# Performance work log

Measured on AMD Instinct MI355X. Metric: run time of the kernel, lower is better.

The kernel has to match this reference:

```python
import jax, jax.numpy as jnp
from jax import lax

D_MODEL = 1024
BATCH = 16
SEQ = 2048
DEPTH = 2
DEC_BATCH = 16
DEC_SEQ = 4096

DN_ALPHA = (2 * DEPTH) ** 0.25
DN_BETA = (8 * DEPTH) ** -0.25
LN_EPS = 1e-5
RMS_EPS = 1e-6

MLA_HEADS = 8
MLA_Q_RANK = 768
MLA_KV_RANK = 256
MLA_NOPE = 64
MLA_ROPE = 32
MLA_V = 64
ROPE_BASE = 10000.0
Q_BLOCK = 128

GLA_HEADS = 4
GLA_DK = 64
GLA_DV = 128
GLA_GATE_RANK = 16
GLA_TAU = 16.0
GLA_CHUNK = 64

AB_WIDTHS = (MLA_Q_RANK, MLA_KV_RANK, MLA_ROPE,
             GLA_HEADS * GLA_DK, GLA_HEADS * GLA_DK, GLA_HEADS * GLA_DV, GLA_HEADS * GLA_DV,
             GLA_GATE_RANK, GLA_GATE_RANK)
AB_IN = sum(AB_WIDTHS)
AB_OUT = MLA_HEADS * MLA_V + GLA_HEADS * GLA_DV

SGU_CHUNK = 128
SGU_HIDDEN = 6 * D_MODEL
SGU_HALF = SGU_HIDDEN // 2
SGU_GROUPS = 8
SGU_GROUP_DIM = SGU_HALF // SGU_GROUPS

FFN_HIDDEN = 2816


def layer_norm(x, g, b):
    xf = x.astype(jnp.float32)
    mu = jnp.mean(xf, axis=-1, keepdims=True)
    var = jnp.mean(jnp.square(xf - mu), axis=-1, keepdims=True)
    return ((xf - mu) * lax.rsqrt(var + LN_EPS) * g.astype(jnp.float32) + b.astype(jnp.float32)).astype(x.dtype)


def rms_norm(x, g):
    xf = x.astype(jnp.float32)
    ms = jnp.mean(jnp.square(xf), axis=-1, keepdims=True)
    return (xf * lax.rsqrt(ms + RMS_EPS) * g.astype(jnp.float32)).astype(x.dtype)


def split_cols(t, widths):
    out, start = [], 0
    for w in widths:
        out.append(t[..., start:start + w])
        start += w
    return out


def swiglu(h, w_gu, w_down):
    gate, up = jnp.split(h @ w_gu, 2, axis=-1)
    return (jax.nn.silu(gate) * up) @ w_down


def rope_tables(seq, dtype):
    inv_freq = 1.0 / (ROPE_BASE ** (jnp.arange(0, MLA_ROPE, 2, dtype=jnp.float32) / MLA_ROPE))
    ang = jnp.arange(seq, dtype=jnp.float32)[:, None] * inv_freq[None, :]
    return jnp.cos(ang).astype(dtype), jnp.sin(ang).astype(dtype)


def apply_rope(x, cos, sin):
    x1, x2 = jnp.split(x, 2, axis=-1)
    return jnp.concatenate([x1 * cos - x2 * sin, x1 * sin + x2 * cos], axis=-1)


def mla_attention(c_q, c_kv, k_r, q_norm, w_uq, kv_norm, w_ukv):
    B, S, _ = c_q.shape
    H = MLA_HEADS
    q = (rms_norm(c_q, q_norm) @ w_uq).reshape(B, S, H, MLA_NOPE + MLA_ROPE)
    kv = (rms_norm(c_kv, kv_norm) @ w_ukv).reshape(B, S, H, MLA_NOPE + MLA_V)
    q_nope, q_rope = q[..., :MLA_NOPE], q[..., MLA_NOPE:]
    k_nope, v = kv[..., :MLA_NOPE], kv[..., MLA_NOPE:]
    cos, sin = rope_tables(S, q.dtype)
    q_rope = apply_rope(q_rope, cos[:, None, :], sin[:, None, :])
    k_rope = apply_rope(k_r, cos, sin)
    scale = (MLA_NOPE + MLA_ROPE) ** -0.5
    nb = S // Q_BLOCK
    qn_b = jnp.moveaxis(q_nope.reshape(B, nb, Q_BLOCK, H, MLA_NOPE), 1, 0)
    qr_b = jnp.moveaxis(q_rope.reshape(B, nb, Q_BLOCK, H, MLA_ROPE), 1, 0)

    def block(args):
        qn, qr = args
        s = (jnp.einsum('bqhd,bkhd->bhqk', qn, k_nope)
             + jnp.einsum('bqhr,bkr->bhqk', qr, k_rope))
        p = jax.nn.softmax(s.astype(jnp.float32) * scale, axis=-1).astype(v.dtype)
        return jnp.einsum('bhqk,bkhd->bqhd', p, v)

    o = lax.map(block, (qn_b, qr_b))
    return jnp.moveaxis(o, 0, 1).reshape(B, S, H * MLA_V)


def gla_chunked(q, k, v, log_a, strict):
    B, S, H, DK = q.shape
    DV = v.shape[-1]
    C = GLA_CHUNK
    n = S // C
    q, k, log_a = (t.reshape(B, n, C, H, DK) for t in (q, k, log_a))
    v = v.reshape(B, n, C, H, DV)
    b = lax.cumsum(log_a, axis=2)
    b_last = b[:, :, -1:]
    q_in = q * jnp.exp(b)
    k_in = k * jnp.exp(-b)
    k_st = k * jnp.exp(b_last - b)
    mask = jnp.tril(jnp.ones((C, C), dtype=bool), k=-1 if strict else 0)
    att = jnp.where(mask, jnp.einsum('bnthd,bnshd->bnhts', q_in, k_in), 0.0)
    o_intra = jnp.einsum('bnhts,bnshe->bnthe', att, v)
    d_state = jnp.einsum('bnshd,bnshe->bnhde', k_st, v)
    decay = jnp.exp(b_last[:, :, 0])

    def step(state, inp):
        ds, dec = inp
        return dec[..., None] * state + ds, state

    s0 = jnp.zeros((B, H, DK, DV), dtype=q.dtype)
    _, s_before = lax.scan(step, s0, (jnp.moveaxis(d_state, 1, 0), jnp.moveaxis(decay, 1, 0)))
    s_before = jnp.moveaxis(s_before, 0, 1)
    o_inter = jnp.einsum('bnthd,bnhde->bnthe', q_in, s_before)
    return (o_intra + o_inter).reshape(B, S, H, DV)


def gla_bidirectional(q, k, v, r, z_f, z_b, w_gate_f, b_gate_f, w_gate_b, b_gate_b, norm_g):
    B, S, _ = q.shape
    H = GLA_HEADS
    f32 = jnp.float32
    qf = q.astype(f32).reshape(B, S, H, GLA_DK) * (GLA_DK ** -0.5)
    kf = k.astype(f32).reshape(B, S, H, GLA_DK)
    vf = v.astype(f32).reshape(B, S, H, GLA_DV)
    la_f = (jax.nn.log_sigmoid((z_f @ w_gate_f + b_gate_f).astype(f32)) / GLA_TAU).reshape(B, S, H, GLA_DK)
    la_b = (jax.nn.log_sigmoid((z_b @ w_gate_b + b_gate_b).astype(f32)) / GLA_TAU).reshape(B, S, H, GLA_DK)
    flip = lambda t: jnp.flip(t, axis=1)
    o_fwd = gla_chunked(qf, kf, vf, la_f, strict=False)
    o_bwd = flip(gla_chunked(flip(qf), flip(kf), flip(vf), flip(la_b), strict=True))
    o = rms_norm(o_fwd + o_bwd, norm_g)
    return o.reshape(B, S, H * GLA_DV).astype(r.dtype) * jax.nn.silu(r)


def mixer_ab(h, w_in, mla_q_norm, mla_w_uq, mla_kv_norm, mla_w_ukv,
             gla_w_gate_f, gla_b_gate_f, gla_w_gate_b, gla_b_gate_b, gla_norm, w_out):
    c_q, c_kv, k_r, q, k, v, r, z_f, z_b = split_cols(h @ w_in, AB_WIDTHS)
    o_a = mla_attention(c_q, c_kv, k_r, mla_q_norm, mla_w_uq, mla_kv_norm, mla_w_ukv)
    o_b = gla_bidirectional(q, k, v, r, z_f, z_b, gla_w_gate_f, gla_b_gate_f,
                            gla_w_gate_b, gla_b_gate_b, gla_norm)
    return jnp.concatenate([o_a, o_b], axis=-1) @ w_out


def mixer_c(h, w_in, ln_g, ln_b, w_s, b_s, w_out):
    B, S, _ = h.shape
    n = S // SGU_CHUNK
    u, v = jnp.split(jax.nn.gelu(h @ w_in, approximate=False), 2, axis=-1)
    v = layer_norm(v, ln_g, ln_b).reshape(B, n, SGU_CHUNK, SGU_GROUPS, SGU_GROUP_DIM)
    v = jnp.einsum('gts,bnsgc->bntgc', w_s, v) + jnp.transpose(b_s)[None, None, :, :, None]
    return (u * v.reshape(B, S, SGU_HALF)) @ w_out


def post_norm(x, f, g, b):
    return layer_norm(DN_ALPHA * x + f, g, b)


def layer_even(x, ffa_gu, ffa_down, ln1_g, ln1_b, w_in, mla_q_norm, mla_w_uq, mla_kv_norm,
               mla_w_ukv, gla_w_gate_f, gla_b_gate_f, gla_w_gate_b, gla_b_gate_b, gla_norm, w_out,
               ln2_g, ln2_b, ffb_gu, ffb_down, ln3_g, ln3_b):
    x = post_norm(x, 0.5 * swiglu(x, ffa_gu, ffa_down), ln1_g, ln1_b)
    x = post_norm(x, mixer_ab(x, w_in, mla_q_norm, mla_w_uq, mla_kv_norm, mla_w_ukv,
                              gla_w_gate_f, gla_b_gate_f, gla_w_gate_b, gla_b_gate_b,
                              gla_norm, w_out), ln2_g, ln2_b)
    return post_norm(x, 0.5 * swiglu(x, ffb_gu, ffb_down), ln3_g, ln3_b)


def layer_odd(x, ffa_gu, ffa_down, ln1_g, ln1_b, sgu_w_in, sgu_ln_g, sgu_ln_b, sgu_w_s, sgu_b_s,
              sgu_w_out, ln2_g, ln2_b, ffb_gu, ffb_down, ln3_g, ln3_b):
    x = post_norm(x, 0.5 * swiglu(x, ffa_gu, ffa_down), ln1_g, ln1_b)
    x = post_norm(x, mixer_c(x, sgu_w_in, sgu_ln_g, sgu_ln_b, sgu_w_s, sgu_b_s, sgu_w_out), ln2_g, ln2_b)
    return post_norm(x, 0.5 * swiglu(x, ffb_gu, ffb_down), ln3_g, ln3_b)


def _dense(key, fan_in, fan_out, scale=1.0):
    return jax.random.normal(key, (fan_in, fan_out), jnp.float32) * (scale * fan_in ** -0.5)


def _gain(key, shape):
    return 1.0 + 0.02 * jax.random.normal(key, shape, jnp.float32)


def _bias(key, shape, scale=0.02):
    return scale * jax.random.normal(key, shape, jnp.float32)


def setup_inputs(seed: int = 0) -> dict:
    key = jax.random.key(seed)
    ks = iter(jax.random.split(key, 64))
    d = D_MODEL
    inp = {}
    inp['x_prompt'] = jax.random.normal(next(ks), (BATCH, SEQ, d), jnp.float32)
    inp['x_sample'] = jax.random.normal(next(ks), (DEC_BATCH, DEC_SEQ, d), jnp.float32)
    inp['l0_ffa_w_gu'] = _dense(next(ks), d, 2 * FFN_HIDDEN)
    inp['l0_ffa_w_down'] = _dense(next(ks), FFN_HIDDEN, d, DN_BETA)
    inp['l0_ln1_g'] = _gain(next(ks), (d,))
    inp['l0_ln1_b'] = _bias(next(ks), (d,))
    inp['l0_w_in'] = _dense(next(ks), d, AB_IN)
    inp['l0_mla_q_norm'] = _gain(next(ks), (MLA_Q_RANK,))
    inp['l0_mla_w_uq'] = _dense(next(ks), MLA_Q_RANK, MLA_HEADS * (MLA_NOPE + MLA_ROPE))
    inp['l0_mla_kv_norm'] = _gain(next(ks), (MLA_KV_RANK,))
    inp['l0_mla_w_ukv'] = _dense(next(ks), MLA_KV_RANK, MLA_HEADS * (MLA_NOPE + MLA_V))
    inp['l0_gla_w_gate_f'] = _dense(next(ks), GLA_GATE_RANK, GLA_HEADS * GLA_DK)
    inp['l0_gla_b_gate_f'] = _bias(next(ks), (GLA_HEADS * GLA_DK,), 0.1)
    inp['l0_gla_w_gate_b'] = _dense(next(ks), GLA_GATE_RANK, GLA_HEADS * GLA_DK)
    inp['l0_gla_b_gate_b'] = _bias(next(ks), (GLA_HEADS * GLA_DK,), 0.1)
    inp['l0_gla_norm'] = _gain(next(ks), (GLA_DV,))
    inp['l0_w_out'] = _dense(next(ks), AB_OUT, d, DN_BETA)
    inp['l0_ln2_g'] = _gain(next(ks), (d,))
    inp['l0_ln2_b'] = _bias(next(ks), (d,))
    inp['l0_ffb_w_gu'] = _dense(next(ks), d, 2 * FFN_HIDDEN)
    inp['l0_ffb_w_down'] = _dense(next(ks), FFN_HIDDEN, d, DN_BETA)
    inp['l0_ln3_g'] = _gain(next(ks), (d,))
    inp['l0_ln3_b'] = _bias(next(ks), (d,))
    inp['l1_ffa_w_gu'] = _dense(next(ks), d, 2 * FFN_HIDDEN)
    inp['l1_ffa_w_down'] = _dense(next(ks), FFN_HIDDEN, d, DN_BETA)
    inp['l1_ln1_g'] = _gain(next(ks), (d,))
    inp['l1_ln1_b'] = _bias(next(ks), (d,))
    inp['l1_sgu_w_in'] = _dense(next(ks), d, SGU_HIDDEN)
    inp['l1_sgu_ln_g'] = _gain(next(ks), (SGU_HALF,))
    inp['l1_sgu_ln_b'] = _bias(next(ks), (SGU_HALF,))
    inp['l1_sgu_w_s'] = jax.random.normal(next(ks), (SGU_GROUPS, SGU_CHUNK, SGU_CHUNK), jnp.float32) * (SGU_CHUNK ** -0.5)
    inp['l1_sgu_b_s'] = _gain(next(ks), (SGU_GROUPS, SGU_CHUNK))
    inp['l1_sgu_w_out'] = _dense(next(ks), SGU_HALF, d, DN_BETA)
    inp['l1_ln2_g'] = _gain(next(ks), (d,))
# ... rest of the reference not shown
```

## Files before the change

### kernel.hip

```cpp
#include <hip/hip_runtime.h>
#include <hip/hip_cooperative_groups.h>
#include <cstdio>
namespace cg = cooperative_groups;

#define LAS __attribute__((address_space(3)))
typedef unsigned short bf16_t;
typedef short bf16x8 __attribute__((ext_vector_type(8)));
typedef float f32x4 __attribute__((ext_vector_type(4)));
typedef float f32x2 __attribute__((ext_vector_type(2)));
typedef unsigned u32x4 __attribute__((ext_vector_type(4)));
typedef unsigned u32x2 __attribute__((ext_vector_type(2)));

#ifndef PM
#define PM 0xFFFF
#endif
#ifndef DUP
#define DUP 0
#endif
constexpr int MTOK = 98304, NPROMPT = 32768, DM = 1024, FH = 2816, LDP = 2624, SH = 3072;
constexpr size_t MiB = 1048576;
constexpr size_t WS_FFN = 0;
constexpr size_t WS_WIN = 66 * MiB;
constexpr size_t WS_UQ = WS_WIN + 5767168;
constexpr size_t WS_UKN = WS_UQ + 1179648;
// ... 136 lines not shown
                for (int m = 0; m < 4; ++m)
#pragma unroll
                    for (int n = 0; n < 2; ++n) acc[a][b][m][n] = (f32x4){0.f, 0.f, 0.f, 0.f};
        cur = nxt; cA = nA; cB = nB; ++ui;
    }
    PG8_WAIT_V(0);
    if (wr == 0) PG8_BAR;
    PG8_BAR;
#undef PG8_SA
#undef PG8_SB
#undef PG8_STAGE
#undef PG8_LDA
#undef PG8_LDB
#undef PG8_MMA
#undef PG8_WAIT_V
#undef PG8_WAIT_L
#undef PG8_BAR
#undef PG8_SCHED
}
}
using pg8::Unit;
typedef f32x4 AccT[2][2][4][2];

struct EpiSwiglu {
    static constexpr bool PERM = true; bf16_t* H;
    __device__ __forceinline__ void operator()(const AccT& acc, const Unit& u, int wr, int wc, int fr, int fq) const {
        const int row0 = u.pm * 256 + wr * 64 + fr, col0 = u.pn * 128 + wc * 32 + 8 * fq;
#pragma unroll
        for (int ai = 0; ai < 2; ++ai)
#pragma unroll
            for (int m = 0; m < 4; ++m) { const f32x4 g0 = acc[ai][0][m][0], g1 = acc[ai][0][m][1], u0 = acc[ai][1][m][0], u1 = acc[ai][1][m][1];
                u32x4 w; w.x = pk(silu(g0[0]) * u0[0], silu(g0[1]) * u0[1]); w.y = pk(silu(g0[2]) * u0[2], silu(g0[3]) * u0[3]);
                w.z = pk(silu(g1[0]) * u1[0], silu(g1[1]) * u1[1]); w.w = pk(silu(g1[2]) * u1[2], silu(g1[3]) * u1[3]);
                *(u32x4*)(H + (size_t)(row0 + ai * 128 + m * 16) * FH + col0) = w; }
    }
};
struct EpiPre {
    static constexpr bool PERM = false; const bf16_t* XB; float* PRE; float cs;
    __device__ __forceinline__ void operator()(const AccT& acc, const Unit& u, int wr, int wc, int fr, int fq) const {
        const int row0 = u.pm * 256 + wr * 64 + fr, col0 = u.pn * 256 + wc * 32 + 4 * fq;
#pragma unroll
        for (int ai = 0; ai < 2; ++ai)
#pragma unroll
            for (int m = 0; m < 4; ++m) { const size_t ro = (size_t)(row0 + ai * 128 + m * 16) * DM + col0;
#pragma unroll
                for (int bj = 0; bj < 2; ++bj)
#pragma unroll
                    for (int n = 0; n < 2; ++n) { const u32x2 xw = *(const u32x2*)(XB + ro + bj * 128 + n * 16); const f32x4 a = acc[ai][bj][m][n];
                        f32x4 o; o[0] = 1.41421356237f * bflo(xw.x) + cs * a[0]; o[1] = 1.41421356237f * bfhi(xw.x) + cs * a[1]; o[2] = 1.41421356237f * bflo(xw.y) + cs * a[2]; o[3] = 1.41421356237f * bfhi(xw.y) + cs * a[3];
                        *(f32x4*)(PRE + ro + bj * 128 + n * 16) = o; } }
    }
};
struct EpiLn {
    static constexpr bool PERM = true; bf16_t* XB; float* X32; bool res32, last; const float* G; const float* B; float cs; unsigned long long* SLOT; unsigned* CNT;
    __device__ __forceinline__ void operator()(AccT& acc, const Unit& u, int wr, int wc, int fr, int fq) const {
        const int row0 = u.pm * 256 + wr * 64 + fr, col0 = u.pn * 256 + wc * 32 + 8 * fq; const float AL = 1.41421356237f;
#pragma unroll
        for (int h2 = 0; h2 < 4; ++h2) { const int ai = h2 >> 1, mb = (h2 & 1) * 2;
            f32x4 xr[2][2][2];
            if (res32) {
#pragma unroll
                for (int mm = 0; mm < 2; ++mm)
#pragma unroll
                    for (int bj = 0; bj < 2; ++bj) { const float* xp = X32 + (size_t)(row0 + ai * 128 + (mb + mm) * 16) * DM + col0 + bj * 128; xr[mm][bj][0] = *(const f32x4*)xp; xr[mm][bj][1] = *(const f32x4*)(xp + 4); }
            } else {
#pragma unroll
                for (int mm = 0; mm < 2; ++mm)
#pragma unroll
                    for (int bj = 0; bj < 2; ++bj) { const u32x4 x = *(const u32x4*)(XB + (size_t)(row0 + ai * 128 + (mb + mm) * 16) * DM + col0 + bj * 128);
                        xr[mm][bj][0] = (f32x4){bflo(x.x), bfhi(x.x), bflo(x.y), bfhi(x.y)}; xr[mm][bj][1] = (f32x4){bflo(x.z), bfhi(x.z), bflo(x.w), bfhi(x.w)}; }
            }
#pragma unroll
            for (int mm = 0; mm < 2; ++mm) { const int m = mb + mm; const int row = row0 + ai * 128 + m * 16; float s1 = 0.f, s2 = 0.f;
#pragma unroll
                for (int bj = 0; bj < 2; ++bj) { const f32x4 v0 = xr[mm][bj][0] * AL + acc[ai][bj][m][0] * cs, v1 = xr[mm][bj][1] * AL + acc[ai][bj][m][1] * cs;
                    acc[ai][bj][m][0] = v0; acc[ai][bj][m][1] = v1;
                    s1 += ((v0[0] + v0[1]) + (v0[2] + v0[3])) + ((v1[0] + v1[1]) + (v1[2] + v1[3]));
                    s2 += (v0[0] * v0[0] + v0[1] * v0[1]) + (v0[2] * v0[2] + v0[3] * v0[3]) + (v1[0] * v1[0] + v1[1] * v1[1]) + (v1[2] * v1[2] + v1[3] * v1[3]); }
                s1 += __shfl_xor(s1, 16); s1 += __shfl_xor(s1, 32); s2 += __shfl_xor(s2, 16); s2 += __shfl_xor(s2, 32);
                if (fq == 0) __hip_atomic_store(SLOT + (size_t)row * 16 + u.pn * 4 + wc, ((unsigned long long)__float_as_uint(s2) << 32) | (unsigned long long)__float_as_uint(s1), __ATOMIC_RELAXED, __HIP_MEMORY_SCOPE_AGENT); }
            asm volatile("" ::: "memory");
        }
        asm volatile("s_waitcnt vmcnt(0)" ::: "memory");
        unsigned* cnt = CNT + ((size_t)u.pm * 2 + wr) * 16;
        if ((fr | fq) == 0) __hip_atomic_fetch_add(cnt, 1u, __ATOMIC_RELAXED, __HIP_MEMORY_SCOPE_AGENT);
        while ((unsigned)__builtin_amdgcn_readfirstlane((int)__hip_atomic_load(cnt, __ATOMIC_RELAXED, __HIP_MEMORY_SCOPE_AGENT)) < 16u) __builtin_amdgcn_s_sleep(1);
        __builtin_amdgcn_fence(__ATOMIC_ACQUIRE, "workgroup"); asm volatile("" ::: "memory");
        f32x4 gv[2][2], bv[2][2];
#pragma unroll
        for (int bt = 0; bt < 3; ++bt) { const int rb = bt * 3, nr = bt == 2 ? 2 : 3;
            unsigned long long sw[3][4];
#pragma unroll
            for (int k = 0; k < 3; ++k) if (k < nr) { const int r8 = rb + k; const unsigned long long* sp = SLOT + (size_t)(row0 + (r8 >> 2) * 128 + (r8 & 3) * 16) * 16 + 4 * fq;
#pragma unroll
                for (int i = 0; i < 4; ++i) sw[k][i] = __hip_atomic_load(sp + i, __ATOMIC_RELAXED, __HIP_MEMORY_SCOPE_AGENT); }
            if (bt == 0) {
#pragma unroll
                for (int bj = 0; bj < 2; ++bj)
#pragma unroll
                    for (int n = 0; n < 2; ++n) { gv[bj][n] = *(const f32x4*)(G + col0 + bj * 128 + 4 * n); bv[bj][n] = *(const f32x4*)(B + col0 + bj * 128 + 4 * n); } }
#pragma unroll
            for (int k = 0; k < 3; ++k) if (k < nr) { const int r8 = rb + k, ai = r8 >> 2, m = r8 & 3; const int row = row0 + ai * 128 + m * 16; float t1 = 0.f, t2 = 0.f;
#pragma unroll
                for (int i = 0; i < 4; ++i) { const unsigned long long w = sw[k][i]; t1 += __uint_as_float((unsigned)w); t2 += __uint_as_float((unsigned)(w >> 32)); }
                t1 += __shfl_xor(t1, 16); t1 += __shfl_xor(t1, 32); t2 += __shfl_xor(t2, 16); t2 += __shfl_xor(t2, 32);
                const float mean = t1 * (1.0f / 1024.0f), var = t2 * (1.0f / 1024.0f) - mean * mean, rstd = rsqrtf(fmaxf(var, 0.f) + 1e-5f);
#pragma unroll
                for (int bj = 0; bj < 2; ++bj) { const f32x4 y0 = (acc[ai][bj][m][0] - mean) * rstd * gv[bj][0] + bv[bj][0], y1 = (acc[ai][bj][m][1] - mean) * rstd * gv[bj][1] + bv[bj][1];
                    *(f32x4*)(X32 + (size_t)row * DM + col0 + bj * 128) = y0; *(f32x4*)(X32 + (size_t)row * DM + col0 + bj * 128 + 4) = y1;
                    if (!last) { u32x4 w; w.x = pk(y0[0], y0[1]); w.y = pk(y0[2], y0[3]); w.z = pk(y1[0], y1[1]); w.w = pk(y1[2], y1[3]); *(u32x4*)(XB + (size_t)row * DM + col0 + bj * 128) = w; } } }
            asm volatile("" ::: "memory");
        }
    }
};
struct EpiWin {
    static constexpr bool PERM = true; bf16_t* P; float* SSQ;
    __device__ __forceinline__ void operator()(const AccT& acc, const Unit& u, int wr, int wc, int fr, int fq) const {
        const int row0 = u.pm * 256 + wr * 64 + fr, col0 = u.pn * 256 + wc * 32 + 8 * fq;
#pragma unroll
        for (int ai = 0; ai < 2; ++ai)
#pragma unroll
            for (int m = 0; m < 4; ++m) { const int row = row0 + ai * 128 + m * 16; float s = 0.f;
#pragma unroll
                for (int bj = 0; bj < 2; ++bj) { f32x4 v0 = acc[ai][bj][m][0], v1 = acc[ai][bj][m][1]; const int c = col0 + bj * 128;
                    s += (v0[0] * v0[0] + v0[1] * v0[1]) + (v0[2] * v0[2] + v0[3] * v0[3]) + (v1[0] * v1[0] + v1[1] * v1[1]) + (v1[2] * v1[2] + v1[3] * v1[3]);
                    if (c < LDP) { u32x4 w; w.x = pk(v0[0], v0[1]); w.y = pk(v0[2], v0[3]); w.z = pk(v1[0], v1[1]); w.w = pk(v1[2], v1[3]); *(u32x4*)(P + (size_t)row * LDP + c) = w; } }
                if (u.pn < 4) { s += __shfl_xor(s, 16); s += __shfl_xor(s, 32); if (fq == 0) SSQ[(size_t)row * 16 + u.pn * 4 + wc] = s; } }
    }
};
struct EpiQ {
    static constexpr bool PERM = false; bf16_t* Q; const float* SSQ; const f32x2* ROPE;
    __device__ __forceinline__ void operator()(const AccT& acc, const Unit& u, int wr, int wc, int fr, int fq) const {
        const int row0 = u.pm * 256 + wr * 64 + fr; const float QS = 0.10206207261596577f * 1.4426950408889634f;
#pragma unroll
        for (int ai = 0; ai < 2; ++ai)
#pragma unroll
            for (int m = 0; m < 4; ++m) { const int row = row0 + ai * 128 + m * 16;
                const f32x4 s0 = *(const f32x4*)(SSQ + (size_t)row * 16), s1 = *(const f32x4*)(SSQ + (size_t)row * 16 + 4), s2 = *(const f32x4*)(SSQ + (size_t)row * 16 + 8);
                const float ss = ((s0[0] + s0[1]) + (s0[2] + s0[3])) + ((s1[0] + s1[1]) + (s1[2] + s1[3])) + ((s2[0] + s2[1]) + (s2[2] + s2[3]));
                const float rs = rsqrtf(ss * (1.0f / 768.0f) + 1e-6f) * QS; const int pos = tok_pos(row);
#pragma unroll
                for (int bj = 0; bj < 2; ++bj) { const int cg = u.pn * 256 + bj * 128 + wc * 32; f32x4 a0 = acc[ai][bj][m][0] * rs, a1 = acc[ai][bj][m][1] * rs;
                    if ((cg % 96) == 64) { const f32x4 t0 = *(const f32x4*)(ROPE + (size_t)pos * 16 + 4 * fq), t1 = *(const f32x4*)(ROPE + (size_t)pos * 16 + 4 * fq + 2);
                        const float cs[4] = {t0[0], t0[2], t1[0], t1[2]}, sn[4] = {t0[1], t0[3], t1[1], t1[3]}; f32x4 o0, o1;
#pragma unroll
                        for (int j = 0; j < 4; ++j) { o0[j] = a0[j] * cs[j] - a1[j] * sn[j]; o1[j] = a0[j] * sn[j] + a1[j] * cs[j]; }
                        a0 = o0; a1 = o1; }
                    u32x2 w0, w1; w0.x = pk(a0[0], a0[1]); w0.y = pk(a0[2], a0[3]); w1.x = pk(a1[0], a1[1]); w1.y = pk(a1[2], a1[3]);
                    *(u32x2*)(Q + (size_t)row * 768 + cg + 4 * fq) = w0; *(u32x2*)(Q + (size_t)row * 768 + cg + 16 + 4 * fq) = w1; }
                asm volatile("" ::: "memory"); }
    }
};
struct EpiKN {
    static constexpr bool PERM = true; bf16_t* KN; const float* SSQ;
    __device__ __forceinline__ void operator()(const AccT& acc, const Unit& u, int wr, int wc, int fr, int fq) const {
        const int row0 = u.pm * 256 + wr * 64 + fr, col0 = u.pn * 256 + wc * 32 + 8 * fq;
#pragma unroll
        for (int ai = 0; ai < 2; ++ai)
#pragma unroll
            for (int m = 0; m < 4; ++m) { const int row = row0 + ai * 128 + m * 16; const f32x4 s3 = *(const f32x4*)(SSQ + (size_t)row * 16 + 12);
                const float rs = rsqrtf(((s3[0] + s3[1]) + (s3[2] + s3[3])) * (1.0f / 256.0f) + 1e-6f);
#pragma unroll
                for (int bj = 0; bj < 2; ++bj) { const f32x4 v0 = acc[ai][bj][m][0] * rs, v1 = acc[ai][bj][m][1] * rs;
// ... 53 lines not shown
                    *(u32x4*)ptr = w; } }
    }
};

template <class Epi> __device__ __forceinline__ void run_gemm(LAS unsigned char* lds, const bf16_t* A, int lda, const bf16_t* Bt, int ldb, int M, int N, int K, const Epi& E) {
    pg8::Gemm g; g.A = A; g.Bt = Bt; g.lda = lda; g.ldb = ldb; g.M = M; g.N = N; g.K = K;
    pg8::StaticOrder S; S.init(M, N, (int)gridDim.x, lbid());
    pg8::gemm_phase<Epi>(lds, g, S, E);
}

__device__ __forceinline__ int mapcol(int mode, int nd) {
    switch (mode) {
        case 1: { const int t = nd >> 8, w = nd & 255; return (w >= 128 ? FH : 0) + t * 128 + (w & 127); }
        case 2: return nd < LDP ? nd : -1;
        case 3: return (nd >> 6) * 128 + (nd & 63);
        case 4: return (nd >> 6) * 128 + 64 + (nd & 63);
        default: return nd;
    }
}
__device__ __forceinline__ void convert_T(LAS unsigned char* lds, const float* src, int ldsrc, int K, int Ndst, bf16_t* dst, int mode, const float* kscale) {
    LAS float* tile = (LAS float*)lds;
    const int tid = ltid(), ntk = K / 64, ntn = Ndst / 256;
    for (int idx = lbid(); idx < ntk * ntn; idx += gridDim.x) {
        const int tk = idx % ntk, tn = idx / ntk;
        const int r0 = tid >> 6, c4 = (tid & 63) * 4; const int ns = mapcol(mode, tn * 256 + c4);
        f32x4 v[8];
#pragma unroll
        for (int i = 0; i < 8; ++i) { const int k = tk * 64 + r0 + 8 * i; v[i] = (f32x4){0.f, 0.f, 0.f, 0.f}; if (ns >= 0) v[i] = *(const f32x4*)(src + (size_t)k * ldsrc + ns); if (kscale) v[i] = v[i] * kscale[k]; }
#pragma unroll
        for (int i = 0; i < 8; ++i) *(LAS f32x4*)(tile + (r0 + 8 * i) * 260 + c4) = v[i];
        __syncthreads();
        const int n = tid >> 1, kh = (tid & 1) * 32;
#pragma unroll
        for (int q = 0; q < 4; ++q) { float x[8];
#pragma unroll
            for (int i = 0; i < 8; ++i) x[i] = tile[(kh + 8 * q + i) * 260 + n];
            u32x4 w; w.x = pk(x[0], x[1]); w.y = pk(x[2], x[3]); w.z = pk(x[4], x[5]); w.w = pk(x[6], x[7]);
            *(u32x4*)(dst + (size_t)(tn * 256 + n) * K + tk * 64 + kh + 8 * q) = w; }
        __syncthreads();
    }
}
#define PIN(k) (p.in[lidx(k)])
__device__ __forceinline__ int lidx(int k) { asm volatile("" : "+s"(k)); return k; }
__device__ __forceinline__ void copyf(float* dst, const float* src, size_t n, size_t gt, size_t nth) { if (gt < n) dst[gt] = src[gt]; }
__device__ __forceinline__ void phase0(LAS unsigned char* lds, const Params& p) {
    unsigned char* ws = p.ws;
    const size_t gt = (size_t)lbid() * 512 + ltid(), nth = (size_t)gridDim.x * 512;
    { bf16_t* XB = (bf16_t*)(ws + WS_XB); const size_t n4 = (size_t)MTOK * DM / 4, np4 = (size_t)NPROMPT * DM / 4; const f32x4* xp = (const f32x4*)PIN(0); const f32x4* xs = (const f32x4*)PIN(1);
      size_t i = gt;
      for (; i + 3 * nth < n4; i += 4 * nth) { f32x4 v[4];
#pragma unroll
          for (int u = 0; u < 4; ++u) { const size_t j = i + u * nth; v[u] = j < np4 ? xp[j] : xs[j - np4]; }
#pragma unroll
          for (int u = 0; u < 4; ++u) { u32x2 w; w.x = pk(v[u][0], v[u][1]); w.y = pk(v[u][2], v[u][3]); ((u32x2*)XB)[i + u * nth] = w; ((f32x4*)p.out)[i + u * nth] = v[u]; } }
      for (; i < n4; i += nth) { const f32x4 v = i < np4 ? xp[i] : xs[i - np4]; u32x2 w; w.x = pk(v[0], v[1]); w.y = pk(v[2], v[3]); ((u32x2*)XB)[i] = w; ((f32x4*)p.out)[i] = v; } }
    { bf16_t* W = (bf16_t*)(ws + WS_WS); const float* wsrc = PIN(30); for (size_t i = gt; i < 8 * 128 * 128 / 2; i += nth) { ((unsigned*)W)[i] = pk(wsrc[2 * i], wsrc[2 * i + 1]); }
      f32x2* R = (f32x2*)(ws + WS_ROPE); for (size_t i = gt; i < 4096 * 16; i += nth) { const int pos = (int)(i >> 4), j = (int)(i & 15);
          const float inv = 1.0f / powf(10000.0f, (float)(2 * j) / 32.0f); const float ang = (float)pos * inv; R[i] = (f32x2){cosf(ang), sinf(ang)}; } }
    { float* SMp = (float*)(ws + WS_SMALL);
#pragma unroll 1
      for (int k = 0; k < 6; ++k) { const int gi = k == 0 ? 4 : k == 1 ? 17 : k == 2 ? 21 : k == 3 ? 25 : k == 4 ? 33 : 37; copyf(SMp + SM_LN + k * 2048, PIN(gi), 1024, gt, nth); copyf(SMp + SM_LN + k * 2048 + 1024, PIN(gi + 1), 1024, gt, nth); }
      copyf(SMp + SM_WGF, PIN(11), 4096, gt, nth); copyf(SMp + SM_WGB, PIN(13), 4096, gt, nth); copyf(SMp + SM_BGF, PIN(12), 256, gt, nth); copyf(SMp + SM_BGB, PIN(14), 256, gt, nth);
      copyf(SMp + SM_GN, PIN(15), 128, gt, nth); copyf(SMp + SM_LNG, PIN(28), 3072, gt, nth); copyf(SMp + SM_LNB, PIN(29), 3072, gt, nth); copyf(SMp + SM_BS, PIN(31), 1024, gt, nth); }
#pragma unroll 1
    for (int f = 0; f < 4; ++f) { const int gi = f == 0 ? 2 : f == 1 ? 19 : f == 2 ? 23 : 35;
        convert_T(lds, PIN(gi), 2 * FH, DM, 2 * FH, (bf16_t*)(ws + WS_FFN + (size_t)f * 17301504), 1, nullptr);
        convert_T(lds, PIN(gi + 1), DM, FH, DM, (bf16_t*)(ws + WS_FFN + (size_t)f * 17301504 + 11534336), 0, nullptr);
    }
    convert_T(lds, PIN(6), LDP, DM, 2816, (bf16_t*)(ws + WS_WIN), 2, nullptr);
    convert_T(lds, PIN(8), 768, 768, 768, (bf16_t*)(ws + WS_UQ), 0, PIN(7));
    convert_T(lds, PIN(10), 1024, 256, 512, (bf16_t*)(ws + WS_UKN), 3, PIN(9));
    convert_T(lds, PIN(10), 1024, 256, 512, (bf16_t*)(ws + WS_UV), 4, PIN(9));
    convert_T(lds, PIN(16), DM, DM, DM, (bf16_t*)(ws + WS_WOUT), 0, nullptr);
    convert_T(lds, PIN(27), 2 * SH, DM, 2 * SH, (bf16_t*)(ws + WS_SIN), 0, nullptr);
    convert_T(lds, PIN(32), DM, SH, DM, (bf16_t*)(ws + WS_SOUT), 0, nullptr);
}

__device__ __forceinline__ void ln_phase(const float* pre, const float* g, const float* b, bf16_t* xb, float* outf) {
    const int wid = ltid() >> 6, lane = ltid() & 63;
    f32x4 gv[4], bv[4];
#pragma unroll
    for (int i = 0; i < 4; ++i) { gv[i] = *(const f32x4*)(g + 4 * lane + 256 * i); bv[i] = *(const f32x4*)(b + 4 * lane + 256 * i); }
    const int nw = gridDim.x * 8;
    for (int row = lbid() * 8 + wid; row < MTOK; row += 2 * nw) {
        const int row2 = row + nw; const bool has2 = row2 < MTOK;
        const float* pr = pre + (size_t)row * DM; const float* pr2 = pre + (size_t)(has2 ? row2 : row) * DM; f32x4 v[4], w[4]; float s = 0.f, s2 = 0.f;
#pragma unroll
        for (int i = 0; i < 4; ++i) { v[i] = *(const f32x4*)(pr + 4 * lane + 256 * i); w[i] = *(const f32x4*)(pr2 + 4 * lane + 256 * i); }
#pragma unroll
        for (int i = 0; i < 4; ++i) { s += (v[i][0] + v[i][1]) + (v[i][2] + v[i][3]); s2 += (w[i][0] + w[i][1]) + (w[i][2] + w[i][3]); }
#pragma unroll
        for (int o = 32; o >= 1; o >>= 1) { s += __shfl_xor(s, o); s2 += __shfl_xor(s2, o); }
        const float mean = s * (1.0f / 1024.0f), mean2 = s2 * (1.0f / 1024.0f); float q = 0.f, q2 = 0.f;
#pragma unroll
        for (int i = 0; i < 4; ++i) { v[i] = v[i] - mean; q += (v[i][0] * v[i][0] + v[i][1] * v[i][1]) + (v[i][2] * v[i][2] + v[i][3] * v[i][3]);
                                      w[i] = w[i] - mean2; q2 += (w[i][0] * w[i][0] + w[i][1] * w[i][1]) + (w[i][2] * w[i][2] + w[i][3] * w[i][3]); }
#pragma unroll
        for (int o = 32; o >= 1; o >>= 1) { q += __shfl_xor(q, o); q2 += __shfl_xor(q2, o); }
        const float rstd = rsqrtf(q * (1.0f / 1024.0f) + 1e-5f), rstd2 = rsqrtf(q2 * (1.0f / 1024.0f) + 1e-5f);
#pragma unroll
        for (int i = 0; i < 4; ++i) { const f32x4 y = v[i] * rstd * gv[i] + bv[i];
            if (xb) { u32x2 t; t.x = pk(y[0], y[1]); t.y = pk(y[2], y[3]); *(u32x2*)(xb + (size_t)row * DM + 4 * lane + 256 * i) = t; }
            if (outf) *(f32x4*)(outf + (size_t)row * DM + 4 * lane + 256 * i) = y; }
        if (has2) {
#pragma unroll
            for (int i = 0; i < 4; ++i) { const f32x4 y = w[i] * rstd2 * gv[i] + bv[i];
                if (xb) { u32x2 t; t.x = pk(y[0], y[1]); t.y = pk(y[2], y[3]); *(u32x2*)(xb + (size_t)row2 * DM + 4 * lane + 256 * i) = t; }
                if (outf) *(f32x4*)(outf + (size_t)row2 * DM + 4 * lane + 256 * i) = y; } }
// ... 320 lines not shown
enum { K_G1 = 0, K_G2, K_LN, K_G3, K_G45, K_ATT, K_GLAC, K_MIX0, K_G7, K_SGU, K_G8, K_MIX1, K_G5A, K_G5B, K_GLAA };
constexpr int NSTEPS = 20;
__device__ __forceinline__ void step_info(int st, int& kind, int& arg, bool& sync) {
    sync = true;
    switch (st) {
        case 0: kind = K_G1; arg = 0; break; case 1: kind = K_G2; arg = 0; break;
        case 2: kind = K_G3; arg = 0; break;
        case 3: kind = K_G45; arg = 0; sync = false; break; case 4: kind = K_G5A; arg = 0; sync = false; break; case 5: kind = K_G5B; arg = 0; sync = false; break; case 6: kind = K_GLAA; arg = 0; break;
        case 7: kind = K_ATT; arg = 0; break; case 8: kind = K_GLAC; arg = 0; break; case 9: kind = K_MIX0; arg = 0; break;
        case 10: kind = K_G1; arg = 1; break; case 11: kind = K_G2; arg = 1; break;
        case 12: kind = K_G1; arg = 2; break; case 13: kind = K_G2; arg = 2; break;
        case 14: kind = K_G7; arg = 0; break; case 15: kind = K_SGU; arg = 0; break; case 16: kind = K_G8; arg = 0; break; case 17: kind = K_MIX1; arg = 0; break;
        case 18: kind = K_G1; arg = 3; break; default: kind = K_G2; arg = 3; break;
    }
}

__device__ __forceinline__ void grid_barrier(unsigned* bar, unsigned target) {
    asm volatile("s_waitcnt vmcnt(0) lgkmcnt(0)" ::: "memory");
    __syncthreads();
    if (threadIdx.x == 0) {
        __builtin_amdgcn_fence(__ATOMIC_RELEASE, "agent");
        asm volatile("s_waitcnt vmcnt(0)" ::: "memory");
        __hip_atomic_fetch_add(bar, 1u, __ATOMIC_RELAXED, __HIP_MEMORY_SCOPE_AGENT);
        while (__hip_atomic_load(bar, __ATOMIC_RELAXED, __HIP_MEMORY_SCOPE_AGENT) < target) __builtin_amdgcn_s_sleep(1);
        __builtin_amdgcn_fence(__ATOMIC_ACQUIRE, "agent");
        asm volatile("s_waitcnt vmcnt(0)" ::: "memory");
    }
    __syncthreads();
}
#define GSYNC(base) do { ++nbar; grid_barrier((unsigned*)((base) + WS_BAR), nbar * gridDim.x); } while (0)
__global__ void __launch_bounds__(512, 2) mega(Params p) {
    extern __shared__ __attribute__((aligned(16))) unsigned char shm[];
    LAS unsigned char* lds = (LAS unsigned char*)shm;
    cg::grid_group grid = cg::this_grid();
    if (ON(15)) phase0(lds, p);
    unsigned nbar = 0;
    grid.sync(); __builtin_amdgcn_fence(__ATOMIC_ACQUIRE, "agent"); asm volatile("s_waitcnt vmcnt(0)" ::: "memory");
#pragma unroll 1
    for (int st = 0; st < NSTEPS; ++st) {
        size_t zoff = 0; asm volatile("" : "+s"(zoff));
        unsigned char* ws = p.ws + zoff; unsigned char* dout = (unsigned char*)p.out + zoff;
        bf16_t* XB = (bf16_t*)(ws + WS_XB); bf16_t* R = (bf16_t*)(ws + WS_R); float* PRE = (float*)dout;
        bf16_t* ST = (bf16_t*)(ws + WS_ST); float* DEC = (float*)(ws + WS_DEC); float* SSQ = (float*)(ws + WS_SSQ); f32x2* STATS = (f32x2*)(ws + WS_STATS);
        bf16_t* Qb = (bf16_t*)(dout + DO_Q); bf16_t* KN = (bf16_t*)(dout + DO_KN); bf16_t* VT = (bf16_t*)(dout + DO_VT); bf16_t* KR = (bf16_t*)(dout + DO_KR);
        const f32x2* ROPE = (const f32x2*)(ws + WS_ROPE); const float* SMp = (const float*)(ws + WS_SMALL);
        int kind, arg; bool dosync; step_info(st, kind, arg, dosync);
        switch (kind) {
            case K_G1: if (ON(K_G1)) { EpiSwiglu E; E.H = R; const int rep = ((DUP & 4) && arg == 0) ? 2 : 1; for (int rr = 0; rr < rep; ++rr) run_gemm(lds, XB, DM, (const bf16_t*)(ws + WS_FFN + (size_t)arg * 17301504), DM, MTOK, 2 * FH, DM, E); } break;
            case K_G2: case K_MIX0: case K_MIX1: if (ON(K_G2)) { EpiLn E;
                const bf16_t* Bt; int lda, K, inst; float cs;
                if (kind == K_G2) { Bt = (const bf16_t*)(ws + WS_FFN + (size_t)arg * 17301504 + 11534336); lda = FH; K = FH; cs = 0.5f; inst = arg == 0 ? 0 : arg == 1 ? 2 : arg == 2 ? 3 : 5; }
                else if (kind == K_MIX0) { Bt = (const bf16_t*)(ws + WS_WOUT); lda = LDP; K = DM; cs = 1.0f; inst = 1; }
                else { Bt = (const bf16_t*)(ws + WS_SOUT); lda = SH; K = SH; cs = 1.0f; inst = 4; }
                E.XB = XB; E.X32 = PRE; E.res32 = inst != 1; E.last = inst == 5; E.G = SMp + SM_LN + inst * 2048; E.B = E.G + 1024; E.cs = cs;
                E.SLOT = (unsigned long long*)(ws + WS_SLOT); E.CNT = (unsigned*)(ws + WS_CNT) + (size_t)inst * 384 * 2 * 16;
                run_gemm(lds, R, lda, Bt, K, MTOK, DM, K, E); } break;
            case K_G3: if (ON(K_G3)) { EpiWin E; E.P = R; E.SSQ = SSQ; run_gemm(lds, XB, DM, (const bf16_t*)(ws + WS_WIN), DM, MTOK, 2816, DM, E); } break;
            case K_G45: if (ON(K_G45)) { kr_pass(R, ROPE, KR);
                EpiQ E; E.Q = Qb; E.SSQ = SSQ; E.ROPE = ROPE; run_gemm(lds, R, LDP, (const bf16_t*)(ws + WS_UQ), 768, MTOK, 768, 768, E); } break;
            case K_G5A: if (ON(K_G5A)) { EpiKN E; E.KN = KN; E.SSQ = SSQ; run_gemm(lds, R + 768, LDP, (const bf16_t*)(ws + WS_UKN), 256, MTOK, 512, 256, E); } break;
            case K_G5B: if (ON(K_G5B)) { EpiVT E; E.VT = VT; E.SSQ = SSQ; run_gemm(lds, (const bf16_t*)(ws + WS_UV), 256, R + 768, LDP, 512, MTOK, 256, E); } break;
            case K_GLAA: if (ON(K_GLAA)) { __syncthreads(); gla_phaseA(lds, SMp, R, ST, DEC); if (DUP & 2) gla_phaseA(lds, SMp, R, ST, DEC); } break;
            case K_ATT: if (ON(K_ATT)) { attn_phase(lds, Qb, KN, KR, VT, R); if (DUP & 1) { __syncthreads(); attn_phase(lds, Qb, KN, KR, VT, R); } gla_scan(ST, DEC); } break;
            case K_GLAC: if (ON(K_GLAC)) { gla_phaseC(lds, SMp, R, ST); if (DUP & 2) gla_phaseC(lds, SMp, R, ST); } break;
            case K_G7: if (ON(K_G7)) { EpiSguV E; E.V = R; E.STATS = STATS; run_gemm(lds, XB, DM, (const bf16_t*)(ws + WS_SIN) + (size_t)SH * DM, DM, MTOK, SH, DM, E); } break;
            case K_SGU: if (ON(K_SGU)) { sgu_phase(lds, R, STATS, SMp + SM_LNG, SMp + SM_LNB, (const bf16_t*)(ws + WS_WS), SMp + SM_BS); } break;
            case K_G8: if (ON(K_G8)) { EpiSguU E; E.V = R; run_gemm(lds, XB, DM, (const bf16_t*)(ws + WS_SIN), DM, MTOK, SH, DM, E); } break;
            default: break;
        }
        if (dosync) GSYNC(ws);
    }
}

constexpr int LDS_BYTES = 131072;
extern "C" void kernel_launch(void* const* d_in, const int* in_sizes, int n_in, void* d_out, int out_size, void* d_ws, size_t ws_size, hipStream_t stream) {
    static int grid_blocks = 0;
    if (!grid_blocks) {
        int dev = 0, cus = 0, per_cu = 0;
        (void)hipGetDevice(&dev);
        (void)hipDeviceGetAttribute(&cus, hipDeviceAttributeMultiprocessorCount, dev);
        (void)hipFuncSetAttribute((const void*)mega, hipFuncAttributeMaxDynamicSharedMemorySize, LDS_BYTES);
        (void)hipOccupancyMaxActiveBlocksPerMultiprocessor(&per_cu, (const void*)mega, 512, LDS_BYTES);
        if (per_cu < 1) per_cu = 1;
        grid_blocks = cus * per_cu;
        if (grid_blocks > 256) grid_blocks = 256;
    }
    Params p{};
    for (int i = 0; i < 39; ++i) p.in[i] = (const float*)d_in[i];
    p.out = (float*)d_out; p.ws = (unsigned char*)d_ws;
    (void)hipMemsetAsync((char*)d_ws + WS_BAR, 0, BAR_ZERO_BYTES, stream);
    void* args[] = {&p};
    hipError_t e = hipLaunchCooperativeKernel((const void*)mega, dim3(grid_blocks), dim3(512), args, LDS_BYTES, stream);
    if (e != hipSuccess) fprintf(stderr, "cooperative launch failed: %s (grid %d)\n", hipGetErrorString(e), grid_blocks);
}
```

Measured before the change: 13.35 ms.

## Keep residual stream in bf16 only and fold barrier zeroing into kernel

Result: faster. 12.81 ms (-4.1%).

```diff
diff --git a/kernel.hip b/kernel.hip
--- a/kernel.hip
+++ b/kernel.hip
@@ -212,28 +212,22 @@
     }
 };
 struct EpiLn {
-    static constexpr bool PERM = true; bf16_t* XB; float* X32; bool res32, last; const float* G; const float* B; float cs; unsigned long long* SLOT; unsigned* CNT;
+    static constexpr bool PERM = true; bf16_t* XB; float* OUTF; const float* G; const float* B; float cs; unsigned long long* SLOT; unsigned* CNT;
     __device__ __forceinline__ void operator()(AccT& acc, const Unit& u, int wr, int wc, int fr, int fq) const {
         const int row0 = u.pm * 256 + wr * 64 + fr, col0 = u.pn * 256 + wc * 32 + 8 * fq; const float AL = 1.41421356237f;
 #pragma unroll
-        for (int h2 = 0; h2 < 4; ++h2) { const int ai = h2 >> 1, mb = (h2 & 1) * 2;
-            f32x4 xr[2][2][2];
-            if (res32) {
-#pragma unroll
-                for (int mm = 0; mm < 2; ++mm)
-#pragma unroll
-                    for (int bj = 0; bj < 2; ++bj) { const float* xp = X32 + (size_t)(row0 + ai * 128 + (mb + mm) * 16) * DM + col0 + bj * 128; xr[mm][bj][0] = *(const f32x4*)xp; xr[mm][bj][1] = *(const f32x4*)(xp + 4); }
-            } else {
-#pragma unroll
-                for (int mm = 0; mm < 2; ++mm)
-#pragma unroll
-                    for (int bj = 0; bj < 2; ++bj) { const u32x4 x = *(const u32x4*)(XB + (size_t)(row0 + ai * 128 + (mb + mm) * 16) * DM + col0 + bj * 128);
-                        xr[mm][bj][0] = (f32x4){bflo(x.x), bfhi(x.x), bflo(x.y), bfhi(x.y)}; xr[mm][bj][1] = (f32x4){bflo(x.z), bfhi(x.z), bflo(x.w), bfhi(x.w)}; }
-            }
-#pragma unroll
-            for (int mm = 0; mm < 2; ++mm) { const int m = mb + mm; const int row = row0 + ai * 128 + m * 16; float s1 = 0.f, s2 = 0.f;
-#pragma unroll
-                for (int bj = 0; bj < 2; ++bj) { const f32x4 v0 = xr[mm][bj][0] * AL + acc[ai][bj][m][0] * cs, v1 = xr[mm][bj][1] * AL + acc[ai][bj][m][1] * cs;
+        for (int ai = 0; ai < 2; ++ai) {
+            u32x4 xw[4][2];
+#pragma unroll
+            for (int m = 0; m < 4; ++m)
+#pragma unroll
+                for (int bj = 0; bj < 2; ++bj) xw[m][bj] = *(const u32x4*)(XB + (size_t)(row0 + ai * 128 + m * 16) * DM + col0 + bj * 128);
+#pragma unroll
+            for (int m = 0; m < 4; ++m) { const int row = row0 + ai * 128 + m * 16; float s1 = 0.f, s2 = 0.f;
+#pragma unroll
+                for (int bj = 0; bj < 2; ++bj) { const u32x4 x = xw[m][bj]; const f32x4 a0 = acc[ai][bj][m][0], a1 = acc[ai][bj][m][1]; f32x4 v0, v1;
+                    v0[0] = AL * bflo(x.x) + cs * a0[0]; v0[1] = AL * bfhi(x.x) + cs * a0[1]; v0[2] = AL * bflo(x.y) + cs * a0[2]; v0[3] = AL * bfhi(x.y) + cs * a0[3];
+                    v1[0] = AL * bflo(x.z) + cs * a1[0]; v1[1] = AL * bfhi(x.z) + cs * a1[1]; v1[2] = AL * bflo(x.w) + cs * a1[2]; v1[3] = AL * bfhi(x.w) + cs * a1[3];
                     acc[ai][bj][m][0] = v0; acc[ai][bj][m][1] = v1;
                     s1 += ((v0[0] + v0[1]) + (v0[2] + v0[3])) + ((v1[0] + v1[1]) + (v1[2] + v1[3]));
                     s2 += (v0[0] * v0[0] + v0[1] * v0[1]) + (v0[2] * v0[2] + v0[3] * v0[3]) + (v1[0] * v1[0] + v1[1] * v1[1]) + (v1[2] * v1[2] + v1[3] * v1[3]); }
@@ -267,8 +261,8 @@
                 const float mean = t1 * (1.0f / 1024.0f), var = t2 * (1.0f / 1024.0f) - mean * mean, rstd = rsqrtf(fmaxf(var, 0.f) + 1e-5f);
 #pragma unroll
                 for (int bj = 0; bj < 2; ++bj) { const f32x4 y0 = (acc[ai][bj][m][0] - mean) * rstd * gv[bj][0] + bv[bj][0], y1 = (acc[ai][bj][m][1] - mean) * rstd * gv[bj][1] + bv[bj][1];
-                    *(f32x4*)(X32 + (size_t)row * DM + col0 + bj * 128) = y0; *(f32x4*)(X32 + (size_t)row * DM + col0 + bj * 128 + 4) = y1;
-                    if (!last) { u32x4 w; w.x = pk(y0[0], y0[1]); w.y = pk(y0[2], y0[3]); w.z = pk(y1[0], y1[1]); w.w = pk(y1[2], y1[3]); *(u32x4*)(XB + (size_t)row * DM + col0 + bj * 128) = w; } } }
+                    if (OUTF) { *(f32x4*)(OUTF + (size_t)row * DM + col0 + bj * 128) = y0; *(f32x4*)(OUTF + (size_t)row * DM + col0 + bj * 128 + 4) = y1; }
+                    else { u32x4 w; w.x = pk(y0[0], y0[1]); w.y = pk(y0[2], y0[3]); w.z = pk(y1[0], y1[1]); w.w = pk(y1[2], y1[3]); *(u32x4*)(XB + (size_t)row * DM + col0 + bj * 128) = w; } } }
             asm volatile("" ::: "memory");
         }
     }
@@ -428,8 +422,9 @@
 #pragma unroll
           for (int u = 0; u < 4; ++u) { const size_t j = i + u * nth; v[u] = j < np4 ? xp[j] : xs[j - np4]; }
 #pragma unroll
-          for (int u = 0; u < 4; ++u) { u32x2 w; w.x = pk(v[u][0], v[u][1]); w.y = pk(v[u][2], v[u][3]); ((u32x2*)XB)[i + u * nth] = w; ((f32x4*)p.out)[i + u * nth] = v[u]; } }
-      for (; i < n4; i += nth) { const f32x4 v = i < np4 ? xp[i] : xs[i - np4]; u32x2 w; w.x = pk(v[0], v[1]); w.y = pk(v[2], v[3]); ((u32x2*)XB)[i] = w; ((f32x4*)p.out)[i] = v; } }
+          for (int u = 0; u < 4; ++u) { u32x2 w; w.x = pk(v[u][0], v[u][1]); w.y = pk(v[u][2], v[u][3]); ((u32x2*)XB)[i + u * nth] = w; } }
+      for (; i < n4; i += nth) { const f32x4 v = i < np4 ? xp[i] : xs[i - np4]; u32x2 w; w.x = pk(v[0], v[1]); w.y = pk(v[2], v[3]); ((u32x2*)XB)[i] = w; } }
+    { unsigned* z = (unsigned*)(ws + WS_BAR); for (size_t i = gt; i < BAR_ZERO_BYTES / 4; i += nth) z[i] = 0u; }
     { bf16_t* W = (bf16_t*)(ws + WS_WS); const float* wsrc = PIN(30); for (size_t i = gt; i < 8 * 128 * 128 / 2; i += nth) { ((unsigned*)W)[i] = pk(wsrc[2 * i], wsrc[2 * i + 1]); }
       f32x2* R = (f32x2*)(ws + WS_ROPE); for (size_t i = gt; i < 4096 * 16; i += nth) { const int pos = (int)(i >> 4), j = (int)(i & 15);
           const float inv = 1.0f / powf(10000.0f, (float)(2 * j) / 32.0f); const float ang = (float)pos * inv; R[i] = (f32x2){cosf(ang), sinf(ang)}; } }
@@ -856,7 +851,7 @@
                 if (kind == K_G2) { Bt = (const bf16_t*)(ws + WS_FFN + (size_t)arg * 17301504 + 11534336); lda = FH; K = FH; cs = 0.5f; inst = arg == 0 ? 0 : arg == 1 ? 2 : arg == 2 ? 3 : 5; }
                 else if (kind == K_MIX0) { Bt = (const bf16_t*)(ws + WS_WOUT); lda = LDP; K = DM; cs = 1.0f; inst = 1; }
                 else { Bt = (const bf16_t*)(ws + WS_SOUT); lda = SH; K = SH; cs = 1.0f; inst = 4; }
-                E.XB = XB; E.X32 = PRE; E.res32 = inst != 1; E.last = inst == 5; E.G = SMp + SM_LN + inst * 2048; E.B = E.G + 1024; E.cs = cs;
+                E.XB = XB; E.OUTF = inst == 5 ? PRE : nullptr; E.G = SMp + SM_LN + inst * 2048; E.B = E.G + 1024; E.cs = cs;
                 E.SLOT = (unsigned long long*)(ws + WS_SLOT); E.CNT = (unsigned*)(ws + WS_CNT) + (size_t)inst * 384 * 2 * 16;
                 run_gemm(lds, R, lda, Bt, K, MTOK, DM, K, E); } break;
             case K_G3: if (ON(K_G3)) { EpiWin E; E.P = R; E.SSQ = SSQ; run_gemm(lds, XB, DM, (const bf16_t*)(ws + WS_WIN), DM, MTOK, 2816, DM, E); } break;
@@ -892,7 +887,6 @@
     Params p{};
     for (int i = 0; i < 39; ++i) p.in[i] = (const float*)d_in[i];
     p.out = (float*)d_out; p.ws = (unsigned char*)d_ws;
-    (void)hipMemsetAsync((char*)d_ws + WS_BAR, 0, BAR_ZERO_BYTES, stream);
     void* args[] = {&p};
     hipError_t e = hipLaunchCooperativeKernel((const void*)mega, dim3(grid_blocks), dim3(512), args, LDS_BYTES, stream);
     if (e != hipSuccess) fprintf(stderr, "cooperative launch failed: %s (grid %d)\n", hipGetErrorString(e), grid_blocks);
```
